# Optimization experiments

Hardware: AMD Instinct MI355X
Metric: run time of the kernel (lower is better)

## Reference

```python
"""Two layers of a bidirectional hybrid encoder trunk.

Each layer (sandwich RMSNorm + adaLN shift/scale/gate from conditioning c around every sub-layer):
  1. half-step SwiGLU FFN (macaron, residual weight 1/2)
  2. parallel token mixing on one shared normalised input h:
       one combined input projection -> [q | k | v | fourier group]
       branch A: differential attention (8 heads, two softmax maps per head, learned lambda,
                 rotary theta=10000 on full head dim, per-head RMSNorm, (1 - lambda_init) scale)
       branch B: FNet mixing: Re(2-D DFT over (positions, group channels)) for 8 channel groups
       each branch projected to D_MODEL, merged by per-channel sigmoid gates computed from h,
       then one output projection
  3. half-step SwiGLU FFN (macaron, residual weight 1/2)
Inputs:  x (BATCH, SEQ, D_MODEL) float32, c (BATCH, D_MODEL) float32, per-layer parameters stacked on a
         leading DEPTH axis.
Output:  (BATCH, SEQ, D_MODEL).
"""
import math
import jax, jax.numpy as jnp
from jax import lax

D_MODEL = 2048
BATCH = 1
SEQ = 16384
DEPTH = 2

N_DIFF_HEADS = 8
DIFF_HEAD_DIM = 64
DIFF_V_DIM = 2 * DIFF_HEAD_DIM
ATTN_WIDTH = N_DIFF_HEADS * 2 * DIFF_HEAD_DIM
N_FNET_GROUPS = 8
FNET_GROUP_DIM = 128
FNET_WIDTH = N_FNET_GROUPS * FNET_GROUP_DIM
IN_PROJ_WIDTH = 3 * ATTN_WIDTH + FNET_WIDTH
N_BRANCHES = 2
D_FF = 5632
N_SUBLAYERS = 3
N_MOD = 3
ROPE_THETA = 10000.0
Q_BLOCK = 128
NORM_EPS = 1e-6
SUBLN_EPS = 1e-5
LAMBDA_STD = 0.1
MACARON_WEIGHT = 0.5


def rms_norm(x, g, eps=NORM_EPS):
    xf = x.astype(jnp.float32)
    y = xf * lax.rsqrt(jnp.mean(xf * xf, axis=-1, keepdims=True) + eps)
    return (y * g.astype(jnp.float32)).astype(x.dtype)


def modulate(xn, shift, scale):
    return xn * (1.0 + scale[:, None, :]) + shift[:, None, :]


def rope_tables(seq, dim):
    pos = jnp.arange(seq, dtype=jnp.float32)
    inv_freq = ROPE_THETA ** (-jnp.arange(0, dim, 2, dtype=jnp.float32) / dim)
    ang = pos[:, None] * inv_freq[None, :]
    return jnp.cos(ang), jnp.sin(ang)


def apply_rope(t, cos, sin):
    half = t.shape[-1] // 2
    tf = t.astype(jnp.float32)
    t1, t2 = tf[..., :half], tf[..., half:]
    c = cos[None, :, None, None, :]
    s = sin[None, :, None, None, :]
    out = jnp.concatenate([t1 * c - t2 * s, t2 * c + t1 * s], axis=-1)
    return out.astype(t.dtype)


def swiglu(h, w_in, w_out):
    gu = h @ w_in
    g, u = jnp.split(gu, 2, axis=-1)
    return (jax.nn.silu(g) * u) @ w_out


def diff_attention(q, k, v, lam, lambda_init, subln_g):
    b, s, h, _, dh = q.shape
    n_blocks = s // Q_BLOCK
    scale = dh ** -0.5
    qb = q.reshape(b, n_blocks, Q_BLOCK, h, 2, dh).transpose(1, 0, 2, 3, 4, 5)

    def block(q_blk):
        sc = jnp.einsum('bqhmd,bkhmd->bhmqk', q_blk, k,
                        preferred_element_type=jnp.float32) * scale
        p = jax.nn.softmax(sc, axis=-1)
        a = p[:, :, 0] - lam * p[:, :, 1]
        return jnp.einsum('bhqk,bkhe->bqhe', a.astype(v.dtype), v)

    o = lax.map(block, qb)
    o = o.transpose(1, 0, 2, 3, 4).reshape(b, s, h, 2 * dh)
    o = rms_norm(o, subln_g, SUBLN_EPS) * (1.0 - lambda_init)
    return o.reshape(b, s, h * 2 * dh)


def fourier_mix(u):
    b, s, _ = u.shape
    uf = u.astype(jnp.float32).reshape(b, s, N_FNET_GROUPS, FNET_GROUP_DIM)
    y = jnp.fft.fftn(uf, axes=(1, 3), norm="ortho").real
    return y.reshape(b, s, FNET_WIDTH).astype(u.dtype)


def setup_inputs(seed: int = 0) -> dict:
    key = jax.random.key(seed)
    ks = jax.random.split(key, 20)
    L, D, F = DEPTH, D_MODEL, D_FF
    nrm = lambda k, shape, fan_in, mult=1.0: jax.random.normal(k, shape, jnp.float32) * (mult * fan_in ** -0.5)
    return {
        "x": jax.random.normal(ks[0], (BATCH, SEQ, D), jnp.float32),
        "c": jax.random.normal(ks[1], (BATCH, D), jnp.float32),
        "ada_w": nrm(ks[2], (L, D, N_SUBLAYERS * N_MOD * D), D, 0.5),
        "ada_b": 0.01 * jax.random.normal(ks[3], (L, N_SUBLAYERS * N_MOD * D), jnp.float32),
        "pre_norm_g": 1.0 + 0.02 * jax.random.normal(ks[4], (L, N_SUBLAYERS, D), jnp.float32),
        "post_norm_g": 1.0 + 0.02 * jax.random.normal(ks[5], (L, N_SUBLAYERS, D), jnp.float32),
        "ffn1_w_in": nrm(ks[6], (L, D, 2 * F), D),
        "ffn1_w_out": nrm(ks[7], (L, F, D), F),
        "mix_w_in": nrm(ks[8], (L, D, IN_PROJ_WIDTH), D),
        "lambda_qk": LAMBDA_STD * jax.random.normal(ks[9], (L, 4, DIFF_HEAD_DIM), jnp.float32),
        "subln_g": 1.0 + 0.02 * jax.random.normal(ks[10], (L, DIFF_V_DIM), jnp.float32),
        "attn_proj": nrm(ks[11], (L, ATTN_WIDTH, D), ATTN_WIDTH),
        "fnet_proj": nrm(ks[12], (L, FNET_WIDTH, D), FNET_WIDTH),
        "branch_gate_w": nrm(ks[13], (L, D, N_BRANCHES * D), D),
        "branch_gate_b": 0.01 * jax.random.normal(ks[14], (L, N_BRANCHES * D), jnp.float32),
        "mix_w_out": nrm(ks[15], (L, D, D), D),
        "ffn2_w_in": nrm(ks[16], (L, D, 2 * F), D),
        "ffn2_w_out": nrm(ks[17], (L, F, D), F),
    }


def reference(x, c, ada_w, ada_b, pre_norm_g, post_norm_g, ffn1_w_in, ffn1_w_out, mix_w_in,
              lambda_qk, subln_g, attn_proj, fnet_proj, branch_gate_w, branch_gate_b, mix_w_out,
              ffn2_w_in, ffn2_w_out):
    b, s, d = x.shape
    cos, sin = rope_tables(s, DIFF_HEAD_DIM)
    c_act = jax.nn.silu(c)
    for l in range(DEPTH):
        lambda_init = 0.8 - 0.6 * math.exp(-0.3 * l)
        mod = (c_act @ ada_w[l] + ada_b[l]).reshape(b, N_SUBLAYERS, N_MOD, d)

        h = modulate(rms_norm(x, pre_norm_g[l, 0]), mod[:, 0, 0], mod[:, 0, 1])
        y = swiglu(h, ffn1_w_in[l], ffn1_w_out[l])
        x = x + MACARON_WEIGHT * mod[:, 0, 2][:, None, :] * rms_norm(y, post_norm_g[l, 0])

        h = modulate(rms_norm(x, pre_norm_g[l, 1]), mod[:, 1, 0], mod[:, 1, 1])
        z = h @ mix_w_in[l]
        q, k, v, u = jnp.split(z, [ATTN_WIDTH, 2 * ATTN_WIDTH, 3 * ATTN_WIDTH], axis=-1)
        q = apply_rope(q.reshape(b, s, N_DIFF_HEADS, 2, DIFF_HEAD_DIM), cos, sin)
        k = apply_rope(k.reshape(b, s, N_DIFF_HEADS, 2, DIFF_HEAD_DIM), cos, sin)
        v = v.reshape(b, s, N_DIFF_HEADS, DIFF_V_DIM)
        lq = lambda_qk[l].astype(jnp.float32)
        lam = jnp.exp(jnp.sum(lq[0] * lq[1])) - jnp.exp(jnp.sum(lq[2] * lq[3])) + lambda_init
        y_attn = diff_attention(q, k, v, lam, lambda_init, subln_g[l]) @ attn_proj[l]
        y_fnet = fourier_mix(u) @ fnet_proj[l]
        gates = jax.nn.sigmoid(h @ branch_gate_w[l] + branch_gate_b[l])
        g_attn, g_fnet = jnp.split(gates, 2, axis=-1)
        y = (g_attn * y_attn + g_fnet * y_fnet) @ mix_w_out[l]
        x = x + mod[:, 1, 2][:, None, :] * rms_norm(y, post_norm_g[l, 1])

        h = modulate(rms_norm(x, pre_norm_g[l, 2]), mod[:, 2, 0], mod[:, 2, 1])
        y = swiglu(h, ffn2_w_in[l], ffn2_w_out[l])
        x = x + MACARON_WEIGHT * mod[:, 2, 2][:, None, :] * rms_norm(y, post_norm_g[l, 2])
    return x
```

## Files before the change

### kernel.hip

```cpp
#include <hip/hip_runtime.h>
#include <hip/hip_bf16.h>
#include <cstdio>
#include <cstdint>
#include <cmath>
namespace pg8 {
#define PG8_LAS __attribute__((address_space(3)))
typedef unsigned short bf16_t;
typedef short bf16x8 __attribute__((ext_vector_type(8)));
typedef float f32x4 __attribute__((ext_vector_type(4)));
typedef unsigned u32x4 __attribute__((ext_vector_type(4)));
constexpr int BM = 256, BK = 64, HALF = 128, HTB = HALF * BK * 2  , STAGE_BYTES = 8 * HTB, NXCD = 8, WGM = 8;

__host__ __device__ __forceinline__ int lds_byte(int r, int c) { const int st = (r >> 4) * 2 + (c >> 5), rr = r & 15, cc = c & 31, ob = rr * 64 + cc * 2; return st * 1024 + (ob ^ (((ob >> 9) & 1) << 5)); }
__host__ __device__ __forceinline__ void stage_rc(int b, int& R, int& C) { const int st = b / 1024, sb = b % 1024, swz = sb ^ (((sb >> 9) & 1) << 5); R = (st >> 1) * 16 + swz / 64; C = (st & 1) * 32 + (swz % 64) / 2; }
__host__ __device__ __forceinline__ int perm32(int rho) { const int n = rho >> 4, i = rho & 15; return 8 * (i >> 2) + 4 * n + (i & 3); }

struct Unit { int pm, pn; };
struct Gemm { const bf16_t* A; const bf16_t* Bt; int M, N, K; };

struct StaticOrder {
    int nM, nN, nwg, G, c;
    __host__ __device__ void init(int M, int N, int G_, int c_) { nM = M / BM; nN = N / BM; nwg = nM * nN; G = G_; c = c_; }
    __host__ __device__ bool next(int i, Unit& u) const {
        const long L = (long)i * G + c; if (L >= nwg) return false;
// ... 30 lines not shown
    static constexpr bool PERM = true, AFTER_DRAIN = false;
    bf16_t* O; int ldc;
    __device__ __forceinline__ void operator()(const f32x4 (&acc)[2][2][4][2], const Unit& u, int wr, int wc, int fr, int fq) const {
        const int row0 = u.pm * BM + wr * 64 + fr, col0 = u.pn * HALF + wc * 32 + 8 * fq;
#pragma unroll
        for (int ai = 0; ai < 2; ++ai)
#pragma unroll
            for (int m = 0; m < 4; ++m) { bf16_t* rowp = O + (size_t)(row0 + ai * HALF + m * 16) * ldc + col0;
                f32x4 o[2];
#pragma unroll
                for (int n = 0; n < 2; ++n) { const f32x4 g = acc[ai][0][m][n], up = acc[ai][1][m][n];
#pragma unroll
                    for (int e = 0; e < 4; ++e) o[n][e] = g[e] * sigmoid_f(g[e]) * up[e]; }
                *(u32x4*)rowp = pack8(o[0], o[1]); }
    }
};
struct EpiMix {
    static constexpr bool PERM = true, AFTER_DRAIN = false;
    bf16_t *Q, *K, *V, *U, *G; const float* cosT; const float* sinT; const float* gbias;
    __device__ __forceinline__ void operator()(const f32x4 (&acc)[2][2][4][2], const Unit& u, int wr, int wc, int fr, int fq) const {
        const int pn = u.pn, row0 = u.pm * BM + wr * 64 + fr;
        if (pn < 8) {
            bf16_t* base = (pn < 4 ? Q : K) + ((pn & 3) * 4 + wc) * 64 + 8 * fq;
#pragma unroll
            for (int ai = 0; ai < 2; ++ai)
#pragma unroll
                for (int m = 0; m < 4; ++m) { const int row = row0 + ai * HALF + m * 16;
                    const f32x4 c0 = *(const f32x4*)(cosT + (size_t)row * 32 + 8 * fq), c1 = *(const f32x4*)(cosT + (size_t)row * 32 + 8 * fq + 4);
                    const f32x4 s0 = *(const f32x4*)(sinT + (size_t)row * 32 + 8 * fq), s1 = *(const f32x4*)(sinT + (size_t)row * 32 + 8 * fq + 4);
                    const f32x4 x1a = acc[ai][0][m][0], x1b = acc[ai][0][m][1], x2a = acc[ai][1][m][0], x2b = acc[ai][1][m][1];
                    const f32x4 o1a = x1a * c0 - x2a * s0, o1b = x1b * c1 - x2b * s1, o2a = x2a * c0 + x1a * s0, o2b = x2b * c1 + x1b * s1;
                    bf16_t* rowp = base + (size_t)row * 1024;
                    *(u32x4*)rowp = pack8(o1a, o1b); *(u32x4*)(rowp + 32) = pack8(o2a, o2b); }
        } else if (pn < 16) {
            bf16_t* base = (pn < 12 ? V : U) + (pn & 3) * BM + wc * 32 + 8 * fq;
#pragma unroll
            for (int ai = 0; ai < 2; ++ai)
#pragma unroll
                for (int m = 0; m < 4; ++m) { bf16_t* rowp = base + (size_t)(row0 + ai * HALF + m * 16) * 1024;
#pragma unroll
                    for (int bj = 0; bj < 2; ++bj) *(u32x4*)(rowp + bj * HALF) = pack8(acc[ai][bj][m][0], acc[ai][bj][m][1]); }
        } else {
            const int col0 = (pn - 16) * BM + wc * 32 + 8 * fq;
            f32x4 bv[2][2];
#pragma unroll
            for (int bj = 0; bj < 2; ++bj)
#pragma unroll
                for (int n = 0; n < 2; ++n) bv[bj][n] = *(const f32x4*)(gbias + col0 + bj * HALF + 4 * n);
#pragma unroll
            for (int ai = 0; ai < 2; ++ai)
#pragma unroll
                for (int m = 0; m < 4; ++m) { bf16_t* rowp = G + (size_t)(row0 + ai * HALF + m * 16) * 4096 + col0;
#pragma unroll
                    for (int bj = 0; bj < 2; ++bj) { f32x4 o[2];
// ... 141 lines not shown
#undef PG8_WAIT_V
#undef PG8_WAIT_L
#undef PG8_BAR
#undef PG8_SCHED
}
}
namespace dattn {
#define DA_LAS __attribute__((address_space(3)))
typedef unsigned short bf16_t;
using bf16x8 = __attribute__((ext_vector_type(8))) short;
using s16x4  = __attribute__((ext_vector_type(4))) short;
using f32x16 = __attribute__((ext_vector_type(16))) float;
using u32x4  = __attribute__((ext_vector_type(4))) unsigned;
constexpr int NW = 8, QBLK = 32, KVBLK = 64, PITCH = 1024, LDO = 2048;
constexpr float SCALE = 0.125f;
constexpr float THR = 8.f;
constexpr int SHM_V = KVBLK * 128 * 2, SHM_K = KVBLK * 64 * 2;
constexpr int OFF_V = 0, OFF_K = 2 * SHM_V, OFF_WS = 2 * SHM_V + 2 * SHM_K, LDS_BYTES = OFF_WS + NW * 64 * 4;
#define DA_KSWZ(row, colB) ((row) * 128 + ((colB) ^ ((((row) >> 1) & 7) << 4)))
#define DA_SBAR() __builtin_amdgcn_sched_barrier(0)
__device__ __forceinline__ int crow(int r, int hi) { return (r & 3) + 8 * (r >> 2) + 4 * hi; }
typedef float cvt_f32x2 __attribute__((ext_vector_type(2))); typedef __bf16 cvt_bf16x2 __attribute__((ext_vector_type(2)));
__device__ __forceinline__ unsigned cvtpk(float lo, float hi) { const cvt_f32x2 v = {lo, hi}; return __builtin_bit_cast(unsigned, __builtin_convertvector(v, cvt_bf16x2)); }
__device__ __forceinline__ void partialSM(f32x16& p0, f32x16& p1, float& m_reg, float& mn, float& alpha) {
  constexpr float C = SCALE * 1.4426950408889634f;
  float pmax = p0[0];
#pragma unroll
  for (int r = 1; r < 16; ++r) pmax = fmaxf(pmax, p0[r]);
#pragma unroll
  for (int r = 0; r < 16; ++r) pmax = fmaxf(pmax, p1[r]);
  { auto rr = __builtin_amdgcn_permlane32_swap(__float_as_uint(pmax), __float_as_uint(pmax), false, false);
    pmax = fmaxf(__uint_as_float(rr[0]), __uint_as_float(rr[1])); }
  if (__builtin_expect(__all(pmax - m_reg <= THR / SCALE), 1)) { mn = m_reg; alpha = 1.f; }
  else { mn = fmaxf(m_reg, pmax); alpha = __builtin_amdgcn_exp2f((m_reg - mn) * C); m_reg = mn; }
  float mnC = -mn * C;
#pragma unroll
  for (int r = 0; r < 16; ++r) p0[r] = fmaf(p0[r], C, mnC);
#pragma unroll
  for (int r = 0; r < 16; ++r) p1[r] = fmaf(p1[r], C, mnC);
#pragma unroll
  for (int r = 0; r < 16; ++r) p0[r] = __builtin_amdgcn_exp2f(p0[r]);
}
__device__ __forceinline__ void finishSM(f32x16& p0, f32x16& p1, float alpha, float& l_reg, bf16x8& pa0, bf16x8& pa1, bf16x8& pa2, bf16x8& pa3) {
#pragma unroll
  for (int r = 0; r < 16; ++r) p1[r] = __builtin_amdgcn_exp2f(p1[r]);
  float ps = 0;
#pragma unroll
  for (int r = 0; r < 16; ++r) ps += p0[r];
#pragma unroll
  for (int r = 0; r < 16; ++r) ps += p1[r];
  { auto rr = __builtin_amdgcn_permlane32_swap(__float_as_uint(ps), __float_as_uint(ps), false, false);
    ps = __uint_as_float(rr[0]) + __uint_as_float(rr[1]); }
  l_reg = l_reg * alpha + ps;
#define DA_PK4(P, BASE, OUT) do { unsigned a0 = cvtpk(P[BASE + 0], P[BASE + 1]), a1 = cvtpk(P[BASE + 2], P[BASE + 3]);   \
    unsigned b0 = cvtpk(P[BASE + 4], P[BASE + 5]), b1 = cvtpk(P[BASE + 6], P[BASE + 7]);                              \
    auto r0 = __builtin_amdgcn_permlane32_swap(a0, b0, false, false); auto r1 = __builtin_amdgcn_permlane32_swap(a1, b1, false, false); \
    u32x4 w = {r0[0], r1[0], r0[1], r1[1]}; OUT = __builtin_bit_cast(bf16x8, w); } while (0)
  DA_PK4(p0, 0, pa0); DA_PK4(p0, 8, pa1); DA_PK4(p1, 0, pa2); DA_PK4(p1, 8, pa3);
}
__device__ __forceinline__ void qkt(f32x16& p0, f32x16& p1, const DA_LAS char* Ks, const bf16x8* qr, int r32, int hi) {
  p0 = f32x16{}; p1 = f32x16{};
#pragma unroll
  for (int d0 = 0; d0 < 4; ++d0) { const int cb = d0 * 32 + hi * 16;
    const bf16x8 b0 = *(const DA_LAS bf16x8*)(Ks + DA_KSWZ(r32, cb));
    const bf16x8 b1 = *(const DA_LAS bf16x8*)(Ks + DA_KSWZ(32 + r32, cb));
    p0 = __builtin_amdgcn_mfma_f32_32x32x16_bf16(b0, qr[d0], p0, 0, 0, 0);
    p1 = __builtin_amdgcn_mfma_f32_32x32x16_bf16(b1, qr[d0], p1, 0, 0, 0); }
}
__device__ __forceinline__ int v_st(int k, int c) { const int kk = (k & ~0xC) | ((k & 4) << 1) | ((k & 8) >> 1); return ((kk >> 3) * 4 + (c >> 5)) * 512 + ((kk & 7) * 32 + (c & 31)) * 2; }
__device__ __forceinline__ int v_rd_base(int lane) { return ((lane & 3) << 3) | (((lane >> 2) & 3) << 6) | (((lane >> 4) & 1) << 5) | (((lane >> 5) & 1) << 8); }
constexpr int v_rd_off(int d0, int ks, int half) { return d0 * 512 + ks * 4096 + half * 2048; }
template <int OFF> __device__ __forceinline__ s16x4 tr_read(int vb) {
  s16x4 r; asm volatile("ds_read_b64_tr_b16 %0, %1 offset:%2" : "=&v"(r) : "v"(vb), "i"(OFF) : "memory"); return r;
}
#define DA_PK(L, H) (bf16x8){L[0], L[1], L[2], L[3], H[0], H[1], H[2], H[3]}
template <int D0> __device__ __forceinline__ void pv_one(f32x16& od, int vb, bf16x8 pa0, bf16x8 pa1, bf16x8 pa2, bf16x8 pa3) {
  const s16x4 l0 = tr_read<v_rd_off(D0, 0, 0)>(vb), h0 = tr_read<v_rd_off(D0, 0, 1)>(vb), l1 = tr_read<v_rd_off(D0, 1, 0)>(vb), h1 = tr_read<v_rd_off(D0, 1, 1)>(vb);
  const s16x4 l2 = tr_read<v_rd_off(D0, 2, 0)>(vb), h2 = tr_read<v_rd_off(D0, 2, 1)>(vb), l3 = tr_read<v_rd_off(D0, 3, 0)>(vb), h3 = tr_read<v_rd_off(D0, 3, 1)>(vb);
  asm volatile("s_waitcnt lgkmcnt(0)" ::: "memory"); DA_SBAR();
  od = __builtin_amdgcn_mfma_f32_32x32x16_bf16(pa0, DA_PK(l0, h0), od, 0, 0, 0);
  od = __builtin_amdgcn_mfma_f32_32x32x16_bf16(pa1, DA_PK(l1, h1), od, 0, 0, 0);
  od = __builtin_amdgcn_mfma_f32_32x32x16_bf16(pa2, DA_PK(l2, h2), od, 0, 0, 0);
  od = __builtin_amdgcn_mfma_f32_32x32x16_bf16(pa3, DA_PK(l3, h3), od, 0, 0, 0);
}
__device__ __forceinline__ void pv_d0(f32x16* o, int vb, bf16x8 pa0, bf16x8 pa1, bf16x8 pa2, bf16x8 pa3) {
  pv_one<0>(o[0], vb, pa0, pa1, pa2, pa3); pv_one<1>(o[1], vb, pa0, pa1, pa2, pa3); pv_one<2>(o[2], vb, pa0, pa1, pa2, pa3); pv_one<3>(o[3], vb, pa0, pa1, pa2, pa3);
}
__device__ __forceinline__ void attn_unit(const bf16_t* __restrict__ Qb, const bf16_t* __restrict__ Kh, const bf16_t* __restrict__ Vh, float* __restrict__ Ob, int seq, DA_LAS char* lds) {
  int tid = threadIdx.x; asm volatile("" : "+v"(tid));
  const int wid = __builtin_amdgcn_readfirstlane(tid >> 6), lane = tid & 63, r32 = lane & 31, hi = lane >> 5;
  DA_LAS char* V_lds = lds + OFF_V; DA_LAS char* K_lds = lds + OFF_K;
  DA_LAS float* ws = (DA_LAS float*)(lds + OFF_WS) + wid * 64; DA_LAS float* li_l = ws; DA_LAS float* al_l = ws + 32;
  float m_reg = -1e30f, l_reg = 0; f32x16 o[4] = {}; bf16x8 qr[4];
  const bf16_t* Qw = Qb + (long)(wid * QBLK + r32) * PITCH + hi * 8;
#pragma unroll
  for (int d0 = 0; d0 < 4; ++d0) qr[d0] = *(const bf16x8*)(Qw + d0 * 16);
  const int sr = tid >> 4, sc = (tid & 15) * 8, vst0 = v_st(sr, sc), vst1 = v_st(32 + sr, sc);
  const int kr = tid >> 3, kc = (tid & 7) * 8, kst = DA_KSWZ(kr, kc * 2);
  const int vb0 = (int)(unsigned)(size_t)V_lds + v_rd_base(lane);
  struct { bf16x8 vs0, vs1, ks0; } sr_[2];
#define DA_SLOAD(i, k0) do { sr_[i].vs0 = *(const bf16x8*)(&Vh[(long)((k0) + sr) * PITCH + sc]); sr_[i].vs1 = *(const bf16x8*)(&Vh[(long)((k0) + 32 + sr) * PITCH + sc]); \
    sr_[i].ks0 = *(const bf16x8*)(&Kh[(long)((k0) + kr) * PITCH + kc]); } while (0)
#define DA_SWRITE(b, i) do { *(DA_LAS bf16x8*)(V_lds + (b) * SHM_V + vst0) = sr_[i].vs0; *(DA_LAS bf16x8*)(V_lds + (b) * SHM_V + vst1) = sr_[i].vs1; \
    *(DA_LAS bf16x8*)(K_lds + (b) * SHM_K + kst) = sr_[i].ks0; } while (0)
#define DA_SWAIT() asm volatile("s_waitcnt vmcnt(3)" ::: "memory")
#define DA_RESC(a) do { if (__any((a) < 1.f)) { if (hi == 0) al_l[r32] = (a); asm volatile("s_waitcnt lgkmcnt(0)" ::: "memory"); \
    _Pragma("unroll") for (int d = 0; d < 4; ++d) _Pragma("unroll") for (int r = 0; r < 16; ++r) o[d][r] *= al_l[crow(r, hi)]; } } while (0)
  f32x16 pA0, pA1, pB0, pB1; float mnA, mnB, alA, alB; bf16x8 pa0, pa1, pa2, pa3; const int NT = seq / KVBLK;
  constexpr int SE = 0, SO = 1;
  DA_SLOAD(SE, 0); asm volatile("s_waitcnt vmcnt(0)" ::: "memory"); DA_SWRITE(0, SE); __syncthreads();
  qkt(pA0, pA1, K_lds, qr, r32, hi); partialSM(pA0, pA1, m_reg, mnA, alA);
  DA_SLOAD(SO, KVBLK); if (2 < NT) DA_SLOAD(SE, 2 * KVBLK);
  DA_SWAIT(); DA_SWRITE(1, SO); __syncthreads();
  for (int j = 1; j + 1 < NT; j += 2) {
    DA_SBAR(); qkt(pB0, pB1, K_lds + SHM_K, qr, r32, hi);
    finishSM(pA0, pA1, alA, l_reg, pa0, pa1, pa2, pa3); DA_SBAR();
    DA_SLOAD(SO, (j + 2) * KVBLK); DA_SBAR();
    pv_d0(o, vb0, pa0, pa1, pa2, pa3); partialSM(pB0, pB1, m_reg, mnB, alB);
    __syncthreads(); DA_SWAIT(); DA_SWRITE(0, SE);
    DA_RESC(alB); __syncthreads();
    DA_SBAR(); qkt(pA0, pA1, K_lds, qr, r32, hi);
    finishSM(pB0, pB1, alB, l_reg, pa0, pa1, pa2, pa3); DA_SBAR();
    if (j + 3 < NT) DA_SLOAD(SE, (j + 3) * KVBLK); DA_SBAR();
    pv_d0(o, vb0 + SHM_V, pa0, pa1, pa2, pa3); partialSM(pA0, pA1, m_reg, mnA, alA);
    __syncthreads(); DA_SWAIT(); DA_SWRITE(1, SO);
    DA_RESC(alA); __syncthreads();
  }
  DA_SBAR(); qkt(pB0, pB1, K_lds + SHM_K, qr, r32, hi);
  finishSM(pA0, pA1, alA, l_reg, pa0, pa1, pa2, pa3); DA_SBAR();
  pv_d0(o, vb0, pa0, pa1, pa2, pa3); partialSM(pB0, pB1, m_reg, mnB, alB);
  __syncthreads(); DA_RESC(alB);
  finishSM(pB0, pB1, alB, l_reg, pa0, pa1, pa2, pa3); DA_SBAR();
  pv_d0(o, vb0 + SHM_V, pa0, pa1, pa2, pa3);
  if (hi == 0) li_l[r32] = l_reg; asm volatile("s_waitcnt lgkmcnt(0)" ::: "memory");
  float rli[16];
#pragma unroll
  for (int r = 0; r < 16; ++r) rli[r] = __builtin_amdgcn_rcpf(li_l[crow(r, hi)]);
  float* Ow = Ob + (long)(wid * QBLK) * LDO;
#pragma unroll
  for (int r = 0; r < 16; ++r) { const int orow = crow(r, hi);
#pragma unroll
    for (int d0 = 0; d0 < 4; ++d0) Ow[(long)orow * LDO + d0 * 32 + r32] = o[d0][r] * rli[r]; }
  asm volatile("s_waitcnt lgkmcnt(0)" ::: "memory"); __syncthreads();
#undef DA_SLOAD
#undef DA_SWRITE
#undef DA_SWAIT
#undef DA_RESC
}
}

constexpr int NWAVES = 8;
constexpr int SEQ = 16384, DM = 2048, FF = 5632, AW = 1024, NHEAD = 8, FW = 1024, NGRP = 8, GD = 128, DEPTH = 2;
constexpr int NMOD = 9 * DM;
constexpr int KSPLIT = 16;
constexpr float NORM_EPS = 1e-6f, SUBLN_EPS = 1e-5f;

constexpr size_t MiB = 1u << 20;
constexpr size_t WS_CTL = 0, CTL_ZERO_BYTES = 1 * MiB;
constexpr size_t WS_COS = 1 * MiB, WS_SIN = 3 * MiB;
constexpr size_t WS_DFTC = 5 * MiB, WS_DFTS = 5 * MiB + 32768, WS_TW = 5 * MiB + 65536;
constexpr size_t WS_MODP = 6 * MiB;
constexpr size_t WS_MODF = 9 * MiB;
constexpr size_t WS_LAM = WS_MODF + (size_t)DEPTH * 9 * DM * 4;
constexpr size_t WS_W = 10 * MiB, W_LAYER = 180 * MiB;
constexpr size_t W_1IN = 0, W_1OUT = 44 * MiB, W_MIX = 66 * MiB, W_AP = 98 * MiB, W_FP = 102 * MiB, W_MO = 106 * MiB, W_2IN = 114 * MiB, W_2OUT = 158 * MiB;
// ... 316 lines not shown
        WI[0] -= WX[0]; WI[1] -= WX[1];
#pragma unroll
        for (int dd = 0; dd < 2; ++dd)
#pragma unroll
            for (int r = 0; r < 16; ++r) { const int k2 = 32 * kb + crow(r, hi), j = 64 * ch + 32 * dd + r32;
                *(LAS unsigned short*)(L + OFF_WR + k2 * WSTR + j * 2) = (unsigned short)f2bf(WR[dd][r]); *(LAS unsigned short*)(L + OFF_WI + k2 * WSTR + j * 2) = (unsigned short)f2bf(WI[dd][r]); }
        LDS_WAIT(); __syncthreads();
        f32x16 Y[2] = {};
#pragma unroll
        for (int kk = 0; kk < 2; ++kk) { const int rb = (64 * ch + 32 * kk + r32) * WSTR + 16 * hi;
#pragma unroll
            for (int jc = 0; jc < 8; ++jc) { const bf16x8 aR = *(const LAS bf16x8*)(L + OFF_WR + rb + 32 * jc), aI = *(const LAS bf16x8*)(L + OFF_WI + rb + 32 * jc);
                Y[kk] = __builtin_amdgcn_mfma_f32_32x32x16_bf16(aR, Cf[jc], Y[kk], 0, 0, 0); Y[kk] = __builtin_amdgcn_mfma_f32_32x32x16_bf16(aI, Sf[jc], Y[kk], 0, 0, 0); } }
#pragma unroll
        for (int kk = 0; kk < 2; ++kk)
#pragma unroll
            for (int r = 0; r < 16; ++r) { const int k2 = 64 * ch + 32 * kk + crow(r, hi); YF[(size_t)(k1 + 128 * k2) * 1024 + g * 128 + 32 * kb + r32] = (bf16)f2bf(Y[kk][r] * NORMF); }
    }
}
#ifndef PHMASK
#define PHMASK 0xffffffffu
#endif
#define PH(k) (((PHMASK) >> (k)) & 1u)
struct Args { const float* in[18]; float* out; unsigned char* ws; };
__global__ void __launch_bounds__(NWAVES * 64, 2) enc_fwd(Args args) {
    extern __shared__ __attribute__((aligned(16))) unsigned char lds[];
    Frame F;
    F.lds = (LAS unsigned char*)lds;
    F.MISC = (volatile LAS unsigned*)(F.lds + MISC_OFF);
    F.tid = threadIdx.x; F.lane = F.tid & 63; F.wave = __builtin_amdgcn_readfirstlane(F.tid >> 6);
    F.G = gridDim.x; { const int bx = blockIdx.x; F.vcu = (F.G % 8 == 0) ? (bx % 8) * (F.G / 8) + bx / 8 : bx; }
    F.ws = args.ws;
    unsigned char* ws = args.ws;
    F.ctl = (gu32*)(ws + WS_CTL);
    In18 in;
#pragma unroll
    for (int i = 0; i < 18; ++i) in.p[i] = args.in[i];
    for (int u = F.tid; u < (LDS_BYTES - LDSCTL_OFF) / 4; u += NWAVES * 64) ((LAS unsigned*)(F.lds + LDSCTL_OFF))[u] = 0u;
    __syncthreads();
    XcdBarrier bar = xcd_barrier_post((unsigned*)(F.ctl + CW_BAR), F.MISC + 8);
#define GRID_BAR() xcd_barrier(bar)

    float* const xres = args.out;
    bf16* const HB = (bf16*)(ws + WS_H); bf16* const YB = (bf16*)(ws + WS_Y); bf16* const ACT = (bf16*)(ws + WS_ACT);
    bf16* const QB = (bf16*)(ws + WS_Q); bf16* const KB = (bf16*)(ws + WS_K); bf16* const VB = (bf16*)(ws + WS_V); bf16* const UB = (bf16*)(ws + WS_U);
    bf16* const GB = (bf16*)(ws + WS_GATE); float* const OB = (float*)(ws + WS_O);
    bf16* const TRE = (bf16*)(ws + WS_TRE); bf16* const TIM = (bf16*)(ws + WS_TIM);
    bf16* const YF = (bf16*)(ws + WS_YF); bf16* const AO = (bf16*)(ws + WS_AO); bf16* const MG = (bf16*)(ws + WS_MG); bf16* const TT = (bf16*)(ws + WS_TT);
    const float* const modf = (const float*)(ws + WS_MODF); const float* const lamv = (const float*)(ws + WS_LAM);
    const float* const cosT = (const float*)(ws + WS_COS); const float* const sinT = (const float*)(ws + WS_SIN);
    const bf16* const dftC = (const bf16*)(ws + WS_DFTC); const bf16* const dftS = (const bf16*)(ws + WS_DFTS); const float* const TW = (const float*)(ws + WS_TW);
#define MODF(l, s, k) (modf + (size_t)(((l) * 3 + (s)) * 3 + (k)) * DM)

    if (PH(0)) p0_prologue(F, in);
    GRID_BAR();
    if (PH(1)) p1_modfin(F, in);
    GRID_BAR();
    if (PH(2)) norm_phase<false, true>(F, in.p[0], xres, nullptr, HB, nullptr, MODF(0, 0, 0), MODF(0, 0, 1));
    GRID_BAR();

    for (int l = 0; l < DEPTH; ++l) {
        const unsigned char* wl = ws + WS_W + (size_t)l * W_LAYER;
        { pg8::Gemm g{HB, (const bf16*)(wl + W_1IN), SEQ, 2 * FF, DM}; pg8::StaticOrder S; S.init(SEQ, 2 * FF, F.G, (int)blockIdx.x);
          pg8::EpiSwiGLU E{ACT, FF};
          if (PH(3)) pg8::gemm_phase<pg8::EpiSwiGLU, pg8::StaticOrder, true, true>(F.lds + RING_OFF, g, S, E); GRID_BAR(); }
        { pg8::Gemm g{ACT, (const bf16*)(wl + W_1OUT), SEQ, DM, FF}; pg8::StaticOrder S; S.init(SEQ, DM, F.G, (int)blockIdx.x);
          pg8::EpiPlain E{YB, DM};
          if (PH(4)) pg8::gemm_phase<pg8::EpiPlain, pg8::StaticOrder, true, true>(F.lds + RING_OFF, g, S, E); GRID_BAR(); }
        if (PH(5)) norm_phase<true, true>(F, xres, xres, YB, HB, MODF(l, 0, 2), MODF(l, 1, 0), MODF(l, 1, 1)); GRID_BAR();
        { pg8::Gemm g{HB, (const bf16*)(wl + W_MIX), SEQ, 8192, DM}; pg8::StaticOrder S; S.init(SEQ, 8192, F.G, (int)blockIdx.x);
          pg8::EpiMix E{QB, KB, VB, UB, GB, cosT, sinT, in.p[14] + (size_t)l * 4096};
          if (PH(6)) pg8::gemm_phase<pg8::EpiMix, pg8::StaticOrder, true, true>(F.lds + RING_OFF, g, S, E); GRID_BAR(); }
        {
            const int xcd = F.vcu >> 5, j = F.vcu & 31;
            if (!PH(7)) {} else if (F.G == 256) {
#pragma unroll 1
                for (int i = 0; i < 4; ++i) { const int vh = 2 * xcd + (i >> 1), qb = (i & 1) * 32 + j;
                    dattn::attn_unit(QB + (size_t)(qb * 256) * 1024 + vh * 64, KB + vh * 64, VB + (vh >> 1) * 128, OB + (size_t)(qb * 256) * 2048 + vh * 128, SEQ, (LAS char*)(F.lds + RING_OFF)); }
            } else {
#pragma unroll 1
                for (int un = F.vcu; un < 1024; un += F.G) { const int vh = un >> 6, qb = un & 63;
                    dattn::attn_unit(QB + (size_t)(qb * 256) * 1024 + vh * 64, KB + vh * 64, VB + (vh >> 1) * 128, OB + (size_t)(qb * 256) * 2048 + vh * 128, SEQ, (LAS char*)(F.lds + RING_OFF)); }
            }
            if (PH(8)) fftA_phase(F, UB, TRE, TIM, dftC, dftS, TW);
            GRID_BAR();
        }
        if (PH(9)) fftB_phase(F, TRE, TIM, YF, dftC, dftS);
        if (PH(10)) combine_phase(F, OB, AO, in.p[10] + (size_t)l * 128, lamv[l], lamv[2 + l]);
        GRID_BAR();
        { pg8::Gemm g{AO, (const bf16*)(wl + W_AP), SEQ, DM, AW}; pg8::StaticOrder S; S.init(SEQ, DM, F.G, (int)blockIdx.x);
          pg8::EpiGate E{GB, nullptr, TT};
          if (PH(11)) pg8::gemm_phase<pg8::EpiGate, pg8::StaticOrder, true, true>(F.lds + RING_OFF, g, S, E); GRID_BAR(); }
        { pg8::Gemm g{YF, (const bf16*)(wl + W_FP), SEQ, DM, FW}; pg8::StaticOrder S; S.init(SEQ, DM, F.G, (int)blockIdx.x);
          pg8::EpiGate E{GB + 2048, TT, MG};
          if (PH(12)) pg8::gemm_phase<pg8::EpiGate, pg8::StaticOrder, true, true>(F.lds + RING_OFF, g, S, E); GRID_BAR(); }
        { pg8::Gemm g{MG, (const bf16*)(wl + W_MO), SEQ, DM, DM}; pg8::StaticOrder S; S.init(SEQ, DM, F.G, (int)blockIdx.x);
          pg8::EpiPlain E{YB, DM};
          if (PH(13)) pg8::gemm_phase<pg8::EpiPlain, pg8::StaticOrder, true, true>(F.lds + RING_OFF, g, S, E); GRID_BAR(); }
        if (PH(14)) norm_phase<true, true>(F, xres, xres, YB, HB, MODF(l, 1, 2), MODF(l, 2, 0), MODF(l, 2, 1)); GRID_BAR();
        { pg8::Gemm g{HB, (const bf16*)(wl + W_2IN), SEQ, 2 * FF, DM}; pg8::StaticOrder S; S.init(SEQ, 2 * FF, F.G, (int)blockIdx.x);
          pg8::EpiSwiGLU E{ACT, FF};
          if (PH(15)) pg8::gemm_phase<pg8::EpiSwiGLU, pg8::StaticOrder, true, true>(F.lds + RING_OFF, g, S, E); GRID_BAR(); }
        { pg8::Gemm g{ACT, (const bf16*)(wl + W_2OUT), SEQ, DM, FF}; pg8::StaticOrder S; S.init(SEQ, DM, F.G, (int)blockIdx.x);
          pg8::EpiPlain E{YB, DM};
          if (PH(16)) pg8::gemm_phase<pg8::EpiPlain, pg8::StaticOrder, true, true>(F.lds + RING_OFF, g, S, E); GRID_BAR(); }
        if (l + 1 < DEPTH) { if (PH(17)) norm_phase<true, true>(F, xres, xres, YB, HB, MODF(l, 2, 2), MODF(l + 1, 0, 0), MODF(l + 1, 0, 1)); GRID_BAR(); }
        else if (PH(17)) norm_phase<true, false>(F, xres, xres, YB, nullptr, MODF(l, 2, 2), nullptr, nullptr);
    }
    if (blockIdx.x == 0 && F.wave == 0) { VM_WAIT(); if (__hip_atomic_load((gu32*)((unsigned*)(F.ctl + CW_BAR) + XB_TMO), RLX_AGENT) != 0u) { const float q = __builtin_nanf(""); for (int c = F.lane; c < DM; c += 64) xres[c] = q; } }
}

extern "C" void kernel_launch(void* const* d_in, const int* in_sizes, int n_in, void* d_out, int out_size, void* d_ws, size_t ws_size, hipStream_t stream) {
    static int grid = 0;
    if (grid == 0) {
        if (n_in != 18 || in_sizes[0] != SEQ * DM || out_size != SEQ * DM || ws_size < WS_END) { fprintf(stderr, "kernel_launch: unexpected shapes: n_in %d in0 %d out %d ws %zu (need %zu)\n", n_in, n_in > 0 ? in_sizes[0] : -1, out_size, ws_size, (size_t)WS_END); grid = -1; return; }
        int dev = 0, cus = 0, per_cu = 0;
        if (hipGetDevice(&dev) != hipSuccess || hipDeviceGetAttribute(&cus, hipDeviceAttributeMultiprocessorCount, dev) != hipSuccess) { grid = -1; return; }
        if (hipFuncSetAttribute((const void*)enc_fwd, hipFuncAttributeMaxDynamicSharedMemorySize, LDS_BYTES) != hipSuccess) { fprintf(stderr, "kernel_launch: hipFuncSetAttribute failed\n"); grid = -1; return; }
        if (hipOccupancyMaxActiveBlocksPerMultiprocessor(&per_cu, (const void*)enc_fwd, NWAVES * 64, LDS_BYTES) != hipSuccess || per_cu < 1) { fprintf(stderr, "kernel_launch: occupancy query reports %d blocks per CU\n", per_cu); }
        (void)hipGetLastError();
        grid = cus;
    }
    if (grid < 0) return;
#ifdef DBG_ZERO_WS
    if (hipMemsetAsync((char*)d_ws, 0, WS_END, stream) != hipSuccess) return;
#else
    if (hipMemsetAsync((char*)d_ws + WS_CTL, 0, CTL_ZERO_BYTES, stream) != hipSuccess) return;
#endif
// ... 8 lines not shown
```

Baseline: 10.12 ms.

## Fold softmax scale into Q, seed QK MFMA with -max, compute row sums via MFMA

The Q projection epilogue now multiplies rotated Q by scale*log2e, so attention scores come out of the MFMA already in log2 units. The running max is subtracted by seeding the first QK^T MFMA accumulator with -max, replacing a per-element FMA pass. Row sums are accumulated on the matrix cores with an extra MFMA against a ones vector instead of VALU adds and a permlane reduction. The K/V prefetch depth drops from two register stages to one with a full vmcnt wait, and a PHREPM repeat macro is added for per-phase timing experiments (inactive by default). In exchange there are more MFMAs, more accumulator registers, and less load latency hiding.

```diff
diff --git a/kernel.hip b/kernel.hip
--- a/kernel.hip
+++ b/kernel.hip
@@ -76,6 +76,7 @@
         const int pn = u.pn, row0 = u.pm * BM + wr * 64 + fr;
         if (pn < 8) {
             bf16_t* base = (pn < 4 ? Q : K) + ((pn & 3) * 4 + wc) * 64 + 8 * fq;
+            const float qs = pn < 4 ? 0.18033688011112042f : 1.0f;
 #pragma unroll
             for (int ai = 0; ai < 2; ++ai)
 #pragma unroll
@@ -83,7 +84,7 @@
                     const f32x4 c0 = *(const f32x4*)(cosT + (size_t)row * 32 + 8 * fq), c1 = *(const f32x4*)(cosT + (size_t)row * 32 + 8 * fq + 4);
                     const f32x4 s0 = *(const f32x4*)(sinT + (size_t)row * 32 + 8 * fq), s1 = *(const f32x4*)(sinT + (size_t)row * 32 + 8 * fq + 4);
                     const f32x4 x1a = acc[ai][0][m][0], x1b = acc[ai][0][m][1], x2a = acc[ai][1][m][0], x2b = acc[ai][1][m][1];
-                    const f32x4 o1a = x1a * c0 - x2a * s0, o1b = x1b * c1 - x2b * s1, o2a = x2a * c0 + x1a * s0, o2b = x2b * c1 + x1b * s1;
+                    const f32x4 o1a = (x1a * c0 - x2a * s0) * qs, o1b = (x1b * c1 - x2b * s1) * qs, o2a = (x2a * c0 + x1a * s0) * qs, o2b = (x2b * c1 + x1b * s1) * qs;
                     bf16_t* rowp = base + (size_t)row * 1024;
                     *(u32x4*)rowp = pack8(o1a, o1b); *(u32x4*)(rowp + 32) = pack8(o2a, o2b); }
         } else if (pn < 16) {
@@ -271,50 +272,45 @@
 __device__ __forceinline__ int crow(int r, int hi) { return (r & 3) + 8 * (r >> 2) + 4 * hi; }
 typedef float cvt_f32x2 __attribute__((ext_vector_type(2))); typedef __bf16 cvt_bf16x2 __attribute__((ext_vector_type(2)));
 __device__ __forceinline__ unsigned cvtpk(float lo, float hi) { const cvt_f32x2 v = {lo, hi}; return __builtin_bit_cast(unsigned, __builtin_convertvector(v, cvt_bf16x2)); }
-__device__ __forceinline__ void partialSM(f32x16& p0, f32x16& p1, float& m_reg, float& mn, float& alpha) {
-  constexpr float C = SCALE * 1.4426950408889634f;
-  float pmax = p0[0];
-#pragma unroll
-  for (int r = 1; r < 16; ++r) pmax = fmaxf(pmax, p0[r]);
+constexpr float THR2 = THR * 1.4426950408889634f;
+template <bool FIRST>
+__device__ __forceinline__ void partialSM(f32x16& p0, f32x16& p1, float& mhat, f32x16& negm, float& alpha) {
+  float pmax = fmaxf(p0[0], p0[1]);
+#pragma unroll
+  for (int r = 2; r < 16; ++r) pmax = fmaxf(pmax, p0[r]);
 #pragma unroll
   for (int r = 0; r < 16; ++r) pmax = fmaxf(pmax, p1[r]);
   { auto rr = __builtin_amdgcn_permlane32_swap(__float_as_uint(pmax), __float_as_uint(pmax), false, false);
     pmax = fmaxf(__uint_as_float(rr[0]), __uint_as_float(rr[1])); }
-  if (__builtin_expect(__all(pmax - m_reg <= THR / SCALE), 1)) { mn = m_reg; alpha = 1.f; }
-  else { mn = fmaxf(m_reg, pmax); alpha = __builtin_amdgcn_exp2f((m_reg - mn) * C); m_reg = mn; }
-  float mnC = -mn * C;
-#pragma unroll
-  for (int r = 0; r < 16; ++r) p0[r] = fmaf(p0[r], C, mnC);
-#pragma unroll
-  for (int r = 0; r < 16; ++r) p1[r] = fmaf(p1[r], C, mnC);
+  alpha = 1.f;
+  if (FIRST || __builtin_expect(__any(pmax > THR2), 0)) {
+    const float dl = FIRST ? pmax : fmaxf(pmax, 0.f);
+    mhat += dl;
+#pragma unroll
+    for (int r = 0; r < 16; ++r) { p0[r] -= dl; p1[r] -= dl; }
+#pragma unroll
+    for (int r = 0; r < 16; ++r) negm[r] = -mhat;
+    if (!FIRST) alpha = __builtin_amdgcn_exp2f(-dl);
+  }
 #pragma unroll
   for (int r = 0; r < 16; ++r) p0[r] = __builtin_amdgcn_exp2f(p0[r]);
 }
-__device__ __forceinline__ void finishSM(f32x16& p0, f32x16& p1, float alpha, float& l_reg, bf16x8& pa0, bf16x8& pa1, bf16x8& pa2, bf16x8& pa3) {
+__device__ __forceinline__ void finishSM(f32x16& p0, f32x16& p1, bf16x8& pa0, bf16x8& pa1, bf16x8& pa2, bf16x8& pa3) {
 #pragma unroll
   for (int r = 0; r < 16; ++r) p1[r] = __builtin_amdgcn_exp2f(p1[r]);
-  float ps = 0;
-#pragma unroll
-  for (int r = 0; r < 16; ++r) ps += p0[r];
-#pragma unroll
-  for (int r = 0; r < 16; ++r) ps += p1[r];
-  { auto rr = __builtin_amdgcn_permlane32_swap(__float_as_uint(ps), __float_as_uint(ps), false, false);
-    ps = __uint_as_float(rr[0]) + __uint_as_float(rr[1]); }
-  l_reg = l_reg * alpha + ps;
 #define DA_PK4(P, BASE, OUT) do { unsigned a0 = cvtpk(P[BASE + 0], P[BASE + 1]), a1 = cvtpk(P[BASE + 2], P[BASE + 3]);   \
     unsigned b0 = cvtpk(P[BASE + 4], P[BASE + 5]), b1 = cvtpk(P[BASE + 6], P[BASE + 7]);                              \
     auto r0 = __builtin_amdgcn_permlane32_swap(a0, b0, false, false); auto r1 = __builtin_amdgcn_permlane32_swap(a1, b1, false, false); \
     u32x4 w = {r0[0], r1[0], r0[1], r1[1]}; OUT = __builtin_bit_cast(bf16x8, w); } while (0)
   DA_PK4(p0, 0, pa0); DA_PK4(p0, 8, pa1); DA_PK4(p1, 0, pa2); DA_PK4(p1, 8, pa3);
 }
-__device__ __forceinline__ void qkt(f32x16& p0, f32x16& p1, const DA_LAS char* Ks, const bf16x8* qr, int r32, int hi) {
-  p0 = f32x16{}; p1 = f32x16{};
+__device__ __forceinline__ void qkt(f32x16& p0, f32x16& p1, const DA_LAS char* Ks, const bf16x8* qr, const f32x16& negm, int r32, int hi) {
 #pragma unroll
   for (int d0 = 0; d0 < 4; ++d0) { const int cb = d0 * 32 + hi * 16;
     const bf16x8 b0 = *(const DA_LAS bf16x8*)(Ks + DA_KSWZ(r32, cb));
     const bf16x8 b1 = *(const DA_LAS bf16x8*)(Ks + DA_KSWZ(32 + r32, cb));
-    p0 = __builtin_amdgcn_mfma_f32_32x32x16_bf16(b0, qr[d0], p0, 0, 0, 0);
-    p1 = __builtin_amdgcn_mfma_f32_32x32x16_bf16(b1, qr[d0], p1, 0, 0, 0); }
+    p0 = __builtin_amdgcn_mfma_f32_32x32x16_bf16(b0, qr[d0], d0 == 0 ? negm : p0, 0, 0, 0);
+    p1 = __builtin_amdgcn_mfma_f32_32x32x16_bf16(b1, qr[d0], d0 == 0 ? negm : p1, 0, 0, 0); }
 }
 __device__ __forceinline__ int v_st(int k, int c) { const int kk = (k & ~0xC) | ((k & 4) << 1) | ((k & 8) >> 1); return ((kk >> 3) * 4 + (c >> 5)) * 512 + ((kk & 7) * 32 + (c & 31)) * 2; }
 __device__ __forceinline__ int v_rd_base(int lane) { return ((lane & 3) << 3) | (((lane >> 2) & 3) << 6) | (((lane >> 4) & 1) << 5) | (((lane >> 5) & 1) << 8); }
@@ -333,63 +329,63 @@
   od = __builtin_amdgcn_mfma_f32_32x32x16_bf16(pa3, DA_PK(l3, h3), od, 0, 0, 0);
 }
 __device__ __forceinline__ void pv_d0(f32x16* o, int vb, bf16x8 pa0, bf16x8 pa1, bf16x8 pa2, bf16x8 pa3) {
-  pv_one<0>(o[0], vb, pa0, pa1, pa2, pa3); pv_one<1>(o[1], vb, pa0, pa1, pa2, pa3); pv_one<2>(o[2], vb, pa0, pa1, pa2, pa3); pv_one<3>(o[3], vb, pa0, pa1, pa2, pa3);
+  pv_one<0>(o[0], vb, pa0, pa1, pa2, pa3); pv_one<1>(o[1], vb, pa0, pa1, pa2, pa3);
+  { const bf16x8 ones = {0x3F80, 0x3F80, 0x3F80, 0x3F80, 0x3F80, 0x3F80, 0x3F80, 0x3F80};
+    o[4] = __builtin_amdgcn_mfma_f32_32x32x16_bf16(pa0, ones, o[4], 0, 0, 0); o[4] = __builtin_amdgcn_mfma_f32_32x32x16_bf16(pa1, ones, o[4], 0, 0, 0);
+    o[4] = __builtin_amdgcn_mfma_f32_32x32x16_bf16(pa2, ones, o[4], 0, 0, 0); o[4] = __builtin_amdgcn_mfma_f32_32x32x16_bf16(pa3, ones, o[4], 0, 0, 0); }
+  pv_one<2>(o[2], vb, pa0, pa1, pa2, pa3); pv_one<3>(o[3], vb, pa0, pa1, pa2, pa3);
 }
 __device__ __forceinline__ void attn_unit(const bf16_t* __restrict__ Qb, const bf16_t* __restrict__ Kh, const bf16_t* __restrict__ Vh, float* __restrict__ Ob, int seq, DA_LAS char* lds) {
   int tid = threadIdx.x; asm volatile("" : "+v"(tid));
   const int wid = __builtin_amdgcn_readfirstlane(tid >> 6), lane = tid & 63, r32 = lane & 31, hi = lane >> 5;
   DA_LAS char* V_lds = lds + OFF_V; DA_LAS char* K_lds = lds + OFF_K;
-  DA_LAS float* ws = (DA_LAS float*)(lds + OFF_WS) + wid * 64; DA_LAS float* li_l = ws; DA_LAS float* al_l = ws + 32;
-  float m_reg = -1e30f, l_reg = 0; f32x16 o[4] = {}; bf16x8 qr[4];
+  DA_LAS float* al_l = (DA_LAS float*)(lds + OFF_WS) + wid * 64;
+  float mhat = 0.f; f32x16 o[5] = {}; f32x16 negm = {}; bf16x8 qr[4];
   const bf16_t* Qw = Qb + (long)(wid * QBLK + r32) * PITCH + hi * 8;
 #pragma unroll
   for (int d0 = 0; d0 < 4; ++d0) qr[d0] = *(const bf16x8*)(Qw + d0 * 16);
   const int sr = tid >> 4, sc = (tid & 15) * 8, vst0 = v_st(sr, sc), vst1 = v_st(32 + sr, sc);
   const int kr = tid >> 3, kc = (tid & 7) * 8, kst = DA_KSWZ(kr, kc * 2);
   const int vb0 = (int)(unsigned)(size_t)V_lds + v_rd_base(lane);
-  struct { bf16x8 vs0, vs1, ks0; } sr_[2];
+  struct { bf16x8 vs0, vs1, ks0; } sr_[1];
 #define DA_SLOAD(i, k0) do { sr_[i].vs0 = *(const bf16x8*)(&Vh[(long)((k0) + sr) * PITCH + sc]); sr_[i].vs1 = *(const bf16x8*)(&Vh[(long)((k0) + 32 + sr) * PITCH + sc]); \
     sr_[i].ks0 = *(const bf16x8*)(&Kh[(long)((k0) + kr) * PITCH + kc]); } while (0)
 #define DA_SWRITE(b, i) do { *(DA_LAS bf16x8*)(V_lds + (b) * SHM_V + vst0) = sr_[i].vs0; *(DA_LAS bf16x8*)(V_lds + (b) * SHM_V + vst1) = sr_[i].vs1; \
     *(DA_LAS bf16x8*)(K_lds + (b) * SHM_K + kst) = sr_[i].ks0; } while (0)
-#define DA_SWAIT() asm volatile("s_waitcnt vmcnt(3)" ::: "memory")
+#define DA_SWAIT() asm volatile("s_waitcnt vmcnt(0)" ::: "memory")
 #define DA_RESC(a) do { if (__any((a) < 1.f)) { if (hi == 0) al_l[r32] = (a); asm volatile("s_waitcnt lgkmcnt(0)" ::: "memory"); \
-    _Pragma("unroll") for (int d = 0; d < 4; ++d) _Pragma("unroll") for (int r = 0; r < 16; ++r) o[d][r] *= al_l[crow(r, hi)]; } } while (0)
-  f32x16 pA0, pA1, pB0, pB1; float mnA, mnB, alA, alB; bf16x8 pa0, pa1, pa2, pa3; const int NT = seq / KVBLK;
-  constexpr int SE = 0, SO = 1;
+    _Pragma("unroll") for (int d = 0; d < 5; ++d) _Pragma("unroll") for (int r = 0; r < 16; ++r) o[d][r] *= al_l[crow(r, hi)]; } } while (0)
+  f32x16 pA0, pA1, pB0, pB1; float alA, alB; bf16x8 pa0, pa1, pa2, pa3; const int NT = seq / KVBLK;
+  constexpr int SE = 0, SO = 0;
   DA_SLOAD(SE, 0); asm volatile("s_waitcnt vmcnt(0)" ::: "memory"); DA_SWRITE(0, SE); __syncthreads();
-  qkt(pA0, pA1, K_lds, qr, r32, hi); partialSM(pA0, pA1, m_reg, mnA, alA);
-  DA_SLOAD(SO, KVBLK); if (2 < NT) DA_SLOAD(SE, 2 * KVBLK);
+  qkt(pA0, pA1, K_lds, qr, negm, r32, hi); partialSM<true>(pA0, pA1, mhat, negm, alA);
+  DA_SLOAD(SO, KVBLK);
   DA_SWAIT(); DA_SWRITE(1, SO); __syncthreads();
   for (int j = 1; j + 1 < NT; j += 2) {
-    DA_SBAR(); qkt(pB0, pB1, K_lds + SHM_K, qr, r32, hi);
-    finishSM(pA0, pA1, alA, l_reg, pa0, pa1, pa2, pa3); DA_SBAR();
-    DA_SLOAD(SO, (j + 2) * KVBLK); DA_SBAR();
-    pv_d0(o, vb0, pa0, pa1, pa2, pa3); partialSM(pB0, pB1, m_reg, mnB, alB);
+    DA_SBAR(); qkt(pB0, pB1, K_lds + SHM_K, qr, negm, r32, hi);
+    finishSM(pA0, pA1, pa0, pa1, pa2, pa3); DA_SBAR();
+    DA_SLOAD(SE, (j + 1) * KVBLK); DA_SBAR();
+    pv_d0(o, vb0, pa0, pa1, pa2, pa3); partialSM<false>(pB0, pB1, mhat, negm, alB);
     __syncthreads(); DA_SWAIT(); DA_SWRITE(0, SE);
     DA_RESC(alB); __syncthreads();
-    DA_SBAR(); qkt(pA0, pA1, K_lds, qr, r32, hi);
-    finishSM(pB0, pB1, alB, l_reg, pa0, pa1, pa2, pa3); DA_SBAR();
-    if (j + 3 < NT) DA_SLOAD(SE, (j + 3) * KVBLK); DA_SBAR();
-    pv_d0(o, vb0 + SHM_V, pa0, pa1, pa2, pa3); partialSM(pA0, pA1, m_reg, mnA, alA);
+    DA_SBAR(); qkt(pA0, pA1, K_lds, qr, negm, r32, hi);
+    finishSM(pB0, pB1, pa0, pa1, pa2, pa3); DA_SBAR();
+    DA_SLOAD(SO, (j + 2) * KVBLK); DA_SBAR();
+    pv_d0(o, vb0 + SHM_V, pa0, pa1, pa2, pa3); partialSM<false>(pA0, pA1, mhat, negm, alA);
     __syncthreads(); DA_SWAIT(); DA_SWRITE(1, SO);
     DA_RESC(alA); __syncthreads();
   }
-  DA_SBAR(); qkt(pB0, pB1, K_lds + SHM_K, qr, r32, hi);
-  finishSM(pA0, pA1, alA, l_reg, pa0, pa1, pa2, pa3); DA_SBAR();
-  pv_d0(o, vb0, pa0, pa1, pa2, pa3); partialSM(pB0, pB1, m_reg, mnB, alB);
+  DA_SBAR(); qkt(pB0, pB1, K_lds + SHM_K, qr, negm, r32, hi);
+  finishSM(pA0, pA1, pa0, pa1, pa2, pa3); DA_SBAR();
+  pv_d0(o, vb0, pa0, pa1, pa2, pa3); partialSM<false>(pB0, pB1, mhat, negm, alB);
   __syncthreads(); DA_RESC(alB);
-  finishSM(pB0, pB1, alB, l_reg, pa0, pa1, pa2, pa3); DA_SBAR();
+  finishSM(pB0, pB1, pa0, pa1, pa2, pa3); DA_SBAR();
   pv_d0(o, vb0 + SHM_V, pa0, pa1, pa2, pa3);
-  if (hi == 0) li_l[r32] = l_reg; asm volatile("s_waitcnt lgkmcnt(0)" ::: "memory");
-  float rli[16];
-#pragma unroll
-  for (int r = 0; r < 16; ++r) rli[r] = __builtin_amdgcn_rcpf(li_l[crow(r, hi)]);
   float* Ow = Ob + (long)(wid * QBLK) * LDO;
 #pragma unroll
-  for (int r = 0; r < 16; ++r) { const int orow = crow(r, hi);
-#pragma unroll
-    for (int d0 = 0; d0 < 4; ++d0) Ow[(long)orow * LDO + d0 * 32 + r32] = o[d0][r] * rli[r]; }
+  for (int r = 0; r < 16; ++r) { const int orow = crow(r, hi); const float rl = __builtin_amdgcn_rcpf(o[4][r]);
+#pragma unroll
+    for (int d0 = 0; d0 < 4; ++d0) Ow[(long)orow * LDO + d0 * 32 + r32] = o[d0][r] * rl; }
   asm volatile("s_waitcnt lgkmcnt(0)" ::: "memory"); __syncthreads();
 #undef DA_SLOAD
 #undef DA_SWRITE
@@ -752,6 +748,10 @@
 #define PHMASK 0xffffffffu
 #endif
 #define PH(k) (((PHMASK) >> (k)) & 1u)
+#ifndef PHREPM
+#define PHREPM 0u
+#endif
+#define REP(k) _Pragma("unroll 1") for (int rep_ = 0; rep_ < (int)(1u + (((PHREPM) >> (k)) & 1u)); ++rep_)
 struct Args { const float* in[18]; float* out; unsigned char* ws; };
 __global__ void __launch_bounds__(NWAVES * 64, 2) enc_fwd(Args args) {
     extern __shared__ __attribute__((aligned(16))) unsigned char lds[];
@@ -782,28 +782,28 @@
     const bf16* const dftC = (const bf16*)(ws + WS_DFTC); const bf16* const dftS = (const bf16*)(ws + WS_DFTS); const float* const TW = (const float*)(ws + WS_TW);
 #define MODF(l, s, k) (modf + (size_t)(((l) * 3 + (s)) * 3 + (k)) * DM)
 
-    if (PH(0)) p0_prologue(F, in);
+    REP(0) if (PH(0)) p0_prologue(F, in);
     GRID_BAR();
-    if (PH(1)) p1_modfin(F, in);
+    REP(1) if (PH(1)) p1_modfin(F, in);
     GRID_BAR();
-    if (PH(2)) norm_phase<false, true>(F, in.p[0], xres, nullptr, HB, nullptr, MODF(0, 0, 0), MODF(0, 0, 1));
+    REP(2) if (PH(2)) norm_phase<false, true>(F, in.p[0], xres, nullptr, HB, nullptr, MODF(0, 0, 0), MODF(0, 0, 1));
     GRID_BAR();
 
     for (int l = 0; l < DEPTH; ++l) {
         const unsigned char* wl = ws + WS_W + (size_t)l * W_LAYER;
         { pg8::Gemm g{HB, (const bf16*)(wl + W_1IN), SEQ, 2 * FF, DM}; pg8::StaticOrder S; S.init(SEQ, 2 * FF, F.G, (int)blockIdx.x);
           pg8::EpiSwiGLU E{ACT, FF};
-          if (PH(3)) pg8::gemm_phase<pg8::EpiSwiGLU, pg8::StaticOrder, true, true>(F.lds + RING_OFF, g, S, E); GRID_BAR(); }
+          REP(3) if (PH(3)) pg8::gemm_phase<pg8::EpiSwiGLU, pg8::StaticOrder, true, true>(F.lds + RING_OFF, g, S, E); GRID_BAR(); }
         { pg8::Gemm g{ACT, (const bf16*)(wl + W_1OUT), SEQ, DM, FF}; pg8::StaticOrder S; S.init(SEQ, DM, F.G, (int)blockIdx.x);
           pg8::EpiPlain E{YB, DM};
-          if (PH(4)) pg8::gemm_phase<pg8::EpiPlain, pg8::StaticOrder, true, true>(F.lds + RING_OFF, g, S, E); GRID_BAR(); }
+          REP(4) if (PH(4)) pg8::gemm_phase<pg8::EpiPlain, pg8::StaticOrder, true, true>(F.lds + RING_OFF, g, S, E); GRID_BAR(); }
         if (PH(5)) norm_phase<true, true>(F, xres, xres, YB, HB, MODF(l, 0, 2), MODF(l, 1, 0), MODF(l, 1, 1)); GRID_BAR();
         { pg8::Gemm g{HB, (const bf16*)(wl + W_MIX), SEQ, 8192, DM}; pg8::StaticOrder S; S.init(SEQ, 8192, F.G, (int)blockIdx.x);
           pg8::EpiMix E{QB, KB, VB, UB, GB, cosT, sinT, in.p[14] + (size_t)l * 4096};
-          if (PH(6)) pg8::gemm_phase<pg8::EpiMix, pg8::StaticOrder, true, true>(F.lds + RING_OFF, g, S, E); GRID_BAR(); }
+          REP(6) if (PH(6)) pg8::gemm_phase<pg8::EpiMix, pg8::StaticOrder, true, true>(F.lds + RING_OFF, g, S, E); GRID_BAR(); }
         {
             const int xcd = F.vcu >> 5, j = F.vcu & 31;
-            if (!PH(7)) {} else if (F.G == 256) {
+            REP(7) if (!PH(7)) {} else if (F.G == 256) {
 #pragma unroll 1
                 for (int i = 0; i < 4; ++i) { const int vh = 2 * xcd + (i >> 1), qb = (i & 1) * 32 + j;
                     dattn::attn_unit(QB + (size_t)(qb * 256) * 1024 + vh * 64, KB + vh * 64, VB + (vh >> 1) * 128, OB + (size_t)(qb * 256) * 2048 + vh * 128, SEQ, (LAS char*)(F.lds + RING_OFF)); }
@@ -812,28 +812,28 @@
                 for (int un = F.vcu; un < 1024; un += F.G) { const int vh = un >> 6, qb = un & 63;
                     dattn::attn_unit(QB + (size_t)(qb * 256) * 1024 + vh * 64, KB + vh * 64, VB + (vh >> 1) * 128, OB + (size_t)(qb * 256) * 2048 + vh * 128, SEQ, (LAS char*)(F.lds + RING_OFF)); }
             }
-            if (PH(8)) fftA_phase(F, UB, TRE, TIM, dftC, dftS, TW);
+            REP(8) if (PH(8)) fftA_phase(F, UB, TRE, TIM, dftC, dftS, TW);
             GRID_BAR();
         }
-        if (PH(9)) fftB_phase(F, TRE, TIM, YF, dftC, dftS);
-        if (PH(10)) combine_phase(F, OB, AO, in.p[10] + (size_t)l * 128, lamv[l], lamv[2 + l]);
+        REP(9) if (PH(9)) fftB_phase(F, TRE, TIM, YF, dftC, dftS);
+        REP(10) if (PH(10)) combine_phase(F, OB, AO, in.p[10] + (size_t)l * 128, lamv[l], lamv[2 + l]);
         GRID_BAR();
         { pg8::Gemm g{AO, (const bf16*)(wl + W_AP), SEQ, DM, AW}; pg8::StaticOrder S; S.init(SEQ, DM, F.G, (int)blockIdx.x);
           pg8::EpiGate E{GB, nullptr, TT};
-          if (PH(11)) pg8::gemm_phase<pg8::EpiGate, pg8::StaticOrder, true, true>(F.lds + RING_OFF, g, S, E); GRID_BAR(); }
+          REP(11) if (PH(11)) pg8::gemm_phase<pg8::EpiGate, pg8::StaticOrder, true, true>(F.lds + RING_OFF, g, S, E); GRID_BAR(); }
         { pg8::Gemm g{YF, (const bf16*)(wl + W_FP), SEQ, DM, FW}; pg8::StaticOrder S; S.init(SEQ, DM, F.G, (int)blockIdx.x);
           pg8::EpiGate E{GB + 2048, TT, MG};
-          if (PH(12)) pg8::gemm_phase<pg8::EpiGate, pg8::StaticOrder, true, true>(F.lds + RING_OFF, g, S, E); GRID_BAR(); }
+          REP(12) if (PH(12)) pg8::gemm_phase<pg8::EpiGate, pg8::StaticOrder, true, true>(F.lds + RING_OFF, g, S, E); GRID_BAR(); }
         { pg8::Gemm g{MG, (const bf16*)(wl + W_MO), SEQ, DM, DM}; pg8::StaticOrder S; S.init(SEQ, DM, F.G, (int)blockIdx.x);
           pg8::EpiPlain E{YB, DM};
-          if (PH(13)) pg8::gemm_phase<pg8::EpiPlain, pg8::StaticOrder, true, true>(F.lds + RING_OFF, g, S, E); GRID_BAR(); }
+          REP(13) if (PH(13)) pg8::gemm_phase<pg8::EpiPlain, pg8::StaticOrder, true, true>(F.lds + RING_OFF, g, S, E); GRID_BAR(); }
         if (PH(14)) norm_phase<true, true>(F, xres, xres, YB, HB, MODF(l, 1, 2), MODF(l, 2, 0), MODF(l, 2, 1)); GRID_BAR();
         { pg8::Gemm g{HB, (const bf16*)(wl + W_2IN), SEQ, 2 * FF, DM}; pg8::StaticOrder S; S.init(SEQ, 2 * FF, F.G, (int)blockIdx.x);
           pg8::EpiSwiGLU E{ACT, FF};
-          if (PH(15)) pg8::gemm_phase<pg8::EpiSwiGLU, pg8::StaticOrder, true, true>(F.lds + RING_OFF, g, S, E); GRID_BAR(); }
+          REP(15) if (PH(15)) pg8::gemm_phase<pg8::EpiSwiGLU, pg8::StaticOrder, true, true>(F.lds + RING_OFF, g, S, E); GRID_BAR(); }
         { pg8::Gemm g{ACT, (const bf16*)(wl + W_2OUT), SEQ, DM, FF}; pg8::StaticOrder S; S.init(SEQ, DM, F.G, (int)blockIdx.x);
           pg8::EpiPlain E{YB, DM};
-          if (PH(16)) pg8::gemm_phase<pg8::EpiPlain, pg8::StaticOrder, true, true>(F.lds + RING_OFF, g, S, E); GRID_BAR(); }
+          REP(16) if (PH(16)) pg8::gemm_phase<pg8::EpiPlain, pg8::StaticOrder, true, true>(F.lds + RING_OFF, g, S, E); GRID_BAR(); }
         if (l + 1 < DEPTH) { if (PH(17)) norm_phase<true, true>(F, xres, xres, YB, HB, MODF(l, 2, 2), MODF(l + 1, 0, 0), MODF(l + 1, 0, 1)); GRID_BAR(); }
         else if (PH(17)) norm_phase<true, false>(F, xres, xres, YB, nullptr, MODF(l, 2, 2), nullptr, nullptr);
     }
```

New measurement: 9.937 ms. About the same (-1.8%).
